# Performance work log

Hardware: AMD Instinct MI355X
Metric: run time of the kernel (lower is better)

Reference implementation:

```python
"""Bidirectional hybrid encoder trunk: interleaved mLSTM / multi-scale pooling token mixers with squared-ReLU MLP channel mixers.

Layer i uses token mixer (i mod 2): 0 = bidirectional mLSTM matrix memory (chunkwise-parallel, stabilised),
1 = multi-scale centred pooling mixer (PoolFormer style). Every layer: x += mixer(RMSNorm(x)); x += MLP(RMSNorm(x)).
A final RMSNorm is applied.

Inputs:  x (BATCH, SEQ, D_MODEL) float32 plus the parameters built in setup_inputs().
Output:  (BATCH, SEQ, D_MODEL).
"""
import jax, jax.numpy as jnp
from jax import lax
import numpy as np

D_MODEL = 1024
BATCH = 8
SEQ = 2048
DEPTH = 2

N_MIXERS = 2
N_MLSTM_LAYERS = (DEPTH + 1) // 2
N_POOL_LAYERS = DEPTH // 2
MLSTM_HEADS = 8
MLSTM_DV = D_MODEL // MLSTM_HEADS
MLSTM_DQK = MLSTM_DV // 2
MLSTM_CHUNK = 64
GATE_SOFTCAP = 15.0
MLSTM_IN_COLS = 2 * MLSTM_HEADS * MLSTM_DQK + 2 * MLSTM_HEADS * MLSTM_DV + 4 * MLSTM_HEADS
POOL_WINDOWS = (2, 4, 8, 16)
POOL_GROUPS = len(POOL_WINDOWS)
POOL_GROUP_DIM = D_MODEL // POOL_GROUPS
D_FF = 4 * D_MODEL
EPS = 1e-6


def _rmsnorm(x, g):
    xf = x.astype(jnp.float32)
    y = xf * lax.rsqrt(jnp.mean(xf * xf, axis=-1, keepdims=True) + EPS)
    return (y * g.astype(jnp.float32)).astype(x.dtype)


def _mlstm_chunkwise(q, k, v, log_i, log_f):
    """One-direction stabilised mLSTM in chunkwise-parallel form.
    q, k: (B,H,S,dk); v: (B,H,S,dv); log_i, log_f: (B,H,S). All float32.
    C_t = f_t C_{t-1} + i_t k_t v_t^T, n_t = f_t n_{t-1} + i_t k_t,
    h_t = (C_t^T q_t) / max(|n_t . q_t|, 1), with running-max stabiliser m.
    """
    B, H, S, dk = q.shape
    dv = v.shape[-1]
    L = MLSTM_CHUNK
    nc = S // L

    def to_chunks(t):
        return jnp.moveaxis(t.reshape((B, H, nc, L) + t.shape[3:]), 2, 0)

    xs = tuple(to_chunks(t) for t in (q, k, v, log_i, log_f))
    lower = jnp.tril(jnp.ones((L, L), dtype=bool))

    def step(carry, inp):
        C, n, m = carry
        qj, kj, vj, ij, fj = inp
        b = jnp.cumsum(fj, axis=-1)
        d = b[..., :, None] - b[..., None, :] + ij[..., None, :]
        d = jnp.where(lower, d, -jnp.inf)
        m_inter = b + m[..., None]
        m_t = jnp.maximum(m_inter, jnp.max(d, axis=-1))
        s = jnp.einsum('bhtd,bhsd->bhts', qj, kj) * jnp.exp(d - m_t[..., None])
        sc = jnp.exp(m_inter - m_t)
        num = jnp.einsum('bhts,bhsv->bhtv', s, vj) + sc[..., None] * jnp.einsum('bhtd,bhdv->bhtv', qj, C)
        den = jnp.sum(s, axis=-1) + sc * jnp.einsum('bhtd,bhd->bht', qj, n)
        h = num / jnp.maximum(jnp.abs(den), jnp.exp(-m_t))[..., None]
        b_last = b[..., -1]
        g = b_last[..., None] - b + ij
        m_new = jnp.maximum(b_last + m, jnp.max(g, axis=-1))
        decay = jnp.exp(b_last + m - m_new)
        wk = jnp.exp(g - m_new[..., None])
        C_new = decay[..., None, None] * C + jnp.einsum('bhs,bhsd,bhsv->bhdv', wk, kj, vj)
        n_new = decay[..., None] * n + jnp.einsum('bhs,bhsd->bhd', wk, kj)
        return (C_new, n_new, m_new), h

    init = (jnp.zeros((B, H, dk, dv), jnp.float32),
            jnp.zeros((B, H, dk), jnp.float32),
            jnp.zeros((B, H), jnp.float32))
    _, hc = lax.scan(step, init, xs)
    return jnp.moveaxis(hc, 0, 2).reshape(B, H, S, dv)


def _mlstm_mixer(u, w_in, gate_b, head_g, w_out):
    B, S, _ = u.shape
    H, dk, dv = MLSTM_HEADS, MLSTM_DQK, MLSTM_DV
    proj = u @ w_in
    cuts = [H * dk, 2 * H * dk, 2 * H * dk + H * dv, 2 * H * dk + 2 * H * dv]
    q, k, v, o, gates = jnp.split(proj, cuts, axis=-1)

    def heads(t, d):
        return t.reshape(B, S, H, d).transpose(0, 2, 1, 3).astype(jnp.float32)

    q = heads(q, dk) * (dk ** -0.5)
    k = heads(k, dk)
    v = heads(v, dv)
    g = gates.astype(jnp.float32) + gate_b.astype(jnp.float32)
    g = GATE_SOFTCAP * jnp.tanh(g / GATE_SOFTCAP)
    g = g.reshape(B, S, 4, H).transpose(2, 0, 3, 1)
    h_fwd = _mlstm_chunkwise(q, k, v, g[0], jax.nn.log_sigmoid(g[1]))

    def flip(t):
        return jnp.flip(t, axis=2)

    h_bwd = flip(_mlstm_chunkwise(flip(q), flip(k), flip(v), flip(g[2]), flip(jax.nn.log_sigmoid(g[3]))))
    h = h_fwd + h_bwd
    h = h * lax.rsqrt(jnp.mean(h * h, axis=-1, keepdims=True) + EPS)
    h = h.transpose(0, 2, 1, 3).reshape(B, S, H * dv) * head_g.astype(jnp.float32)
    h = (h * jax.nn.sigmoid(o.astype(jnp.float32))).astype(u.dtype)
    return h @ w_out


def _centred_mean(a, w):
    """Mean over positions [t - w//2, t + w - w//2) clipped to the sequence (valid-count average). a: (B,S,C)."""
    B, S, C = a.shape
    csum = jnp.concatenate([jnp.zeros((B, 1, C), jnp.float32),
                            jnp.cumsum(a.astype(jnp.float32), axis=1)], axis=1)
    t = np.arange(S)
    lo = np.clip(t - w // 2, 0, S)
    hi = np.clip(t + w - w // 2, 0, S)
    count = (hi - lo).astype(np.float32)
    return (csum[:, hi] - csum[:, lo]) / count[None, :, None]


def _pool_mixer(u, w_in, w_group, w_out, scale):
    B, S, _ = u.shape
    a = u @ w_in
    groups = jnp.split(a, POOL_GROUPS, axis=-1)
    pooled = jnp.stack([_centred_mean(gp, w) - gp.astype(jnp.float32)
                        for gp, w in zip(groups, POOL_WINDOWS)], axis=2)
    mixed = jnp.einsum('bsgc,gcd->bsgd', pooled.astype(u.dtype), w_group).reshape(B, S, D_MODEL)
    return (mixed @ w_out) * scale


def _mlp(u, w1, w2):
    return jnp.square(jax.nn.relu(u @ w1)) @ w2


def setup_inputs(seed: int = 0) -> dict:
    key = jax.random.key(seed)
    ks = jax.random.split(key, 16)
    D = D_MODEL

    def nrm(k, shape, fan_in):
        return jax.random.normal(k, shape, jnp.float32) * (fan_in ** -0.5)

    def gain(k, shape):
        return 1.0 + 0.02 * jax.random.normal(k, shape, jnp.float32)

    x = jax.random.normal(ks[0], (BATCH, SEQ, D), jnp.float32)
    mix_norm_g = gain(ks[1], (DEPTH, D))
    mlp_norm_g = gain(ks[2], (DEPTH, D))
    mlstm_w_in = nrm(ks[3], (N_MLSTM_LAYERS, D, MLSTM_IN_COLS), D)
    f_base = jnp.linspace(3.0, 6.0, MLSTM_HEADS, dtype=jnp.float32)
    zero = jnp.zeros_like(f_base)
    base = jnp.stack([zero, f_base, zero, f_base])[None]
    mlstm_gate_b = (base + 0.1 * jax.random.normal(ks[4], (N_MLSTM_LAYERS, 4, MLSTM_HEADS), jnp.float32)
                    ).reshape(N_MLSTM_LAYERS, 4 * MLSTM_HEADS)
    mlstm_head_g = gain(ks[5], (N_MLSTM_LAYERS, MLSTM_HEADS * MLSTM_DV))
    mlstm_w_out = nrm(ks[6], (N_MLSTM_LAYERS, MLSTM_HEADS * MLSTM_DV, D), MLSTM_HEADS * MLSTM_DV)
    pool_w_in = nrm(ks[7], (N_POOL_LAYERS, D, D), D)
    pool_w_group = nrm(ks[8], (N_POOL_LAYERS, POOL_GROUPS, POOL_GROUP_DIM, POOL_GROUP_DIM), POOL_GROUP_DIM)
    pool_w_out = nrm(ks[9], (N_POOL_LAYERS, D, D), D)
    pool_scale = gain(ks[10], (N_POOL_LAYERS, D))
    mlp_w1 = nrm(ks[11], (DEPTH, D, D_FF), D)
    mlp_w2 = nrm(ks[12], (DEPTH, D_FF, D), D_FF)
    final_norm_g = gain(ks[13], (D,))
    return {'x': x, 'mix_norm_g': mix_norm_g, 'mlp_norm_g': mlp_norm_g,
            'mlstm_w_in': mlstm_w_in, 'mlstm_gate_b': mlstm_gate_b, 'mlstm_head_g': mlstm_head_g,
            'mlstm_w_out': mlstm_w_out, 'pool_w_in': pool_w_in, 'pool_w_group': pool_w_group,
            'pool_w_out': pool_w_out, 'pool_scale': pool_scale, 'mlp_w1': mlp_w1, 'mlp_w2': mlp_w2,
            'final_norm_g': final_norm_g}


def reference(x, mix_norm_g, mlp_norm_g, mlstm_w_in, mlstm_gate_b, mlstm_head_g, mlstm_w_out,
              pool_w_in, pool_w_group, pool_w_out, pool_scale, mlp_w1, mlp_w2, final_norm_g):
    for i in range(DEPTH):
        j = i // N_MIXERS
        u = _rmsnorm(x, mix_norm_g[i])
        if i % N_MIXERS == 0:
            x = x + _mlstm_mixer(u, mlstm_w_in[j], mlstm_gate_b[j], mlstm_head_g[j], mlstm_w_out[j])
        else:
            x = x + _pool_mixer(u, pool_w_in[j], pool_w_group[j], pool_w_out[j], pool_scale[j])
        u = _rmsnorm(x, mlp_norm_g[i])
        x = x + _mlp(u, mlp_w1[i], mlp_w2[i])
    return _rmsnorm(x, final_norm_g)
```

## Files before the change

### kernel.hip

```cpp
#include <hip/hip_runtime.h>
#include <hip/hip_cooperative_groups.h>
#include <cstdio>
#include <cstdint>
namespace cg = cooperative_groups;
#ifndef EXP
#define EXP 0
#endif

#define LAS __attribute__((address_space(3)))
typedef unsigned short bf16_t;
typedef short bf16x8 __attribute__((ext_vector_type(8)));
typedef float f32x4 __attribute__((ext_vector_type(4)));
typedef unsigned u32x4 __attribute__((ext_vector_type(4)));
typedef unsigned u32x2 __attribute__((ext_vector_type(2)));

constexpr int D = 1024, BATCH = 8, SEQ = 2048, M = BATCH * SEQ, NH = 8, DK = 64, DV = 128, FF = 4096;
constexpr int NIN = 3104, NQKVO = 3072;
constexpr float EPS = 1e-6f, SOFTCAP = 15.0f;

constexpr size_t MiB = 1u << 20;
constexpr size_t WS_WIN = 2 * MiB, WS_WO = 9 * MiB, WS_PIN = 11 * MiB, WS_WG = 13 * MiB, WS_PO = 14 * MiB;
constexpr size_t WS_W1 = 16 * MiB  , WS_W2 = 32 * MiB  ;
constexpr size_t WS_U = 48 * MiB;
constexpr size_t WS_BIG = 80 * MiB;
// ... 161 lines not shown
#undef PG8_SA
#undef PG8_SB
#undef PG8_STAGE
#undef PG8_LDA
#undef PG8_LDB
#undef PG8_MMA
#undef PG8_WAIT_V
#undef PG8_WAIT_L
#undef PG8_BAR
#undef PG8_SCHED
}
}


#define XB_TMO      128
#define XB_XCNT(j)  (256  + 64 * (j))
#define XB_XSUB(j)  (1280 + 64 * (j))
#define XB_XGEN(j)  (2304 + 64 * (j))
#define XB_TOP      3328
#define XB_TOPGEN   3392
#define XCD_BAR_WORDS 3456
#define XB_SPIN_CAP (1u << 18)
__device__ __forceinline__ unsigned xb_ld(unsigned* p)              { return __hip_atomic_load(p, __ATOMIC_RELAXED, __HIP_MEMORY_SCOPE_AGENT); }
__device__ __forceinline__ unsigned xb_add(unsigned* p, unsigned v) { return __hip_atomic_fetch_add(p, v, __ATOMIC_RELAXED, __HIP_MEMORY_SCOPE_AGENT); }
__device__ __forceinline__ unsigned xb_xcc_id() { return (unsigned)__builtin_amdgcn_s_getreg((3 << 11) | 20) & 0xFu; }
#define XB_SPIN(cond, bar) do { unsigned _sp = 0; while (cond) { __builtin_amdgcn_s_sleep(1); \
    if ((++_sp & 255u) == 0u) { if (xb_ld(&(bar)[XB_TMO])) break; if (_sp > XB_SPIN_CAP) { atomicAdd(&(bar)[XB_TMO], 1u); break; } } } } while (0)
struct XcdBarrier { unsigned* bar; unsigned x; volatile LAS unsigned* st; };
__device__ __forceinline__ XcdBarrier xcd_barrier_post(unsigned* bar, volatile LAS unsigned* st) {
    XcdBarrier b; b.bar = bar; b.x = xb_xcc_id(); b.st = st;
    if (threadIdx.x == 0) (void)xb_add(&bar[XB_XCNT(b.x)], 1u);
    return b;
}
__device__ __forceinline__ void xcd_barrier_complete(unsigned* bar, unsigned x, unsigned& nloc, unsigned& nx) {
    const unsigned G = gridDim.x * gridDim.y * gridDim.z;
    unsigned sum, cnt, mine, sp = 0u;
    for (;;) {
        sum = 0u; cnt = 0u; mine = 0u;
#pragma unroll
        for (unsigned j = 0; j < 16; ++j) { const unsigned c = xb_ld(&bar[XB_XCNT(j)]); sum += c; cnt += (c > 0u) ? 1u : 0u; mine = (j == x) ? c : mine; }
        if (sum == G) break;
        __builtin_amdgcn_s_sleep(1);
        if ((++sp & 255u) == 0u) { if (xb_ld(&bar[XB_TMO])) break; if (sp > XB_SPIN_CAP) { atomicAdd(&bar[XB_TMO], 1u); break; } }
    }
    nloc = mine > 0u ? mine : 1u; nx = cnt > 0u ? cnt : 1u;
}
__device__ __forceinline__ void xcd_barrier(unsigned* const bbar, volatile LAS unsigned* const bst) {
    asm volatile("s_waitcnt vmcnt(0)" ::: "memory");
    __syncthreads();
    if (threadIdx.x == 0) {
        unsigned* bar = bbar; const unsigned bx = xb_xcc_id();
        __builtin_amdgcn_s_waitcnt(0);
        unsigned nloc = bst[0], nx = bst[1];
        if (nloc == 0u) { xcd_barrier_complete(bar, bx, nloc, nx); bst[0] = nloc; bst[1] = nx; }
        const unsigned old = xb_add(&bar[XB_XSUB(bx)], 1u);
        const unsigned gen = old / nloc;
        if (old + 1u == (gen + 1u) * nloc) {
            __builtin_amdgcn_fence(__ATOMIC_RELEASE, "agent");
            asm volatile("s_waitcnt vmcnt(0)" ::: "memory");
            const unsigned og = xb_add(&bar[XB_TOP], 1u);
            const unsigned tg = og / nx;
            if (og + 1u == (tg + 1u) * nx) xb_add(&bar[XB_TOPGEN], 1u);
            else XB_SPIN(xb_ld(&bar[XB_TOPGEN]) == tg, bar);
            __builtin_amdgcn_fence(__ATOMIC_ACQUIRE, "agent");
            xb_add(&bar[XB_XGEN(bx)], 1u);
            asm volatile("s_waitcnt vmcnt(0)" ::: "memory");
        } else {
            XB_SPIN(xb_ld(&bar[XB_XGEN(bx)]) == gen, bar);
            __builtin_amdgcn_fence(__ATOMIC_ACQUIRE, "agent");
            asm volatile("s_waitcnt vmcnt(0)" ::: "memory");
        }
    }
    __syncthreads();
}

__device__ __forceinline__ float wave_sum(float v) {
#pragma unroll
    for (int o = 1; o < 64; o <<= 1) v += __shfl_xor(v, o);
    return v;
}
__device__ __forceinline__ float wave_incl_sum(float v, int lane) {
#pragma unroll
    for (int o = 1; o < 64; o <<= 1) { const float t = __shfl_up(v, o); if (lane >= o) v += t; }
    return v;
}
__device__ __forceinline__ float wave_incl_max(float v, int lane) {
#pragma unroll
    for (int o = 1; o < 64; o <<= 1) { const float t = __shfl_up(v, o); if (lane >= o) v = fmaxf(v, t); }
    return v;
}

__device__ __forceinline__ void transpose_item(const float* W, int K, int N, bf16_t* WT, LAS float* scr, int item, int lane, const float* kgain = nullptr) {
    const int nblk = N / 32, kb = item / nblk, nb = item % nblk, k0 = 64 * kb, n0 = 32 * nb;
#pragma unroll
    for (int i = 0; i < 32; ++i) { const int kk = 2 * i + (lane >> 5); const float gk = kgain ? kgain[k0 + kk] : 1.f; scr[kk * 33 + (lane & 31)] = W[(size_t)(k0 + kk) * N + n0 + (lane & 31)] * gk; }
    asm volatile("s_waitcnt lgkmcnt(0)" ::: "memory");
    const int c = lane & 7;
#pragma unroll
    for (int j = 0; j < 4; ++j) { const int n = (lane >> 3) + 8 * j; const LAS float* s = scr + (8 * c) * 33 + n;
        u32x4 o; o.x = cvt_pk_bf16(s[0 * 33], s[1 * 33]); o.y = cvt_pk_bf16(s[2 * 33], s[3 * 33]); o.z = cvt_pk_bf16(s[4 * 33], s[5 * 33]); o.w = cvt_pk_bf16(s[6 * 33], s[7 * 33]);
        *(u32x4*)(WT + (size_t)(n0 + n) * K + k0 + 8 * c) = o; }
    asm volatile("s_waitcnt lgkmcnt(0)" ::: "memory");
}

__device__ __forceinline__ void rms_row_bf16(const float* xrow, const float* g, bf16_t* orow, int lane) {
    const f32x4* xr = (const f32x4*)xrow + lane; const f32x4* gr = (const f32x4*)g + lane;
    f32x4 v[4]; float s = 0.f;
#pragma unroll
    for (int j = 0; j < 4; ++j) { v[j] = xr[64 * j]; s += (v[j].x * v[j].x + v[j].y * v[j].y) + (v[j].z * v[j].z + v[j].w * v[j].w); }
    const float r = 1.0f / sqrtf(wave_sum(s) * (1.f / D) + EPS);
    u32x2* o8 = (u32x2*)orow + lane;
#pragma unroll
    for (int j = 0; j < 4; ++j) { const f32x4 gg = gr[64 * j]; u32x2 w; w.x = cvt_pk_bf16(v[j].x * r * gg.x, v[j].y * r * gg.y); w.y = cvt_pk_bf16(v[j].z * r * gg.z, v[j].w * r * gg.w); o8[64 * j] = w; }
}
__device__ __forceinline__ void rms_row_f32(const float* xrow, const float* g, float* orow, int lane) {
    const f32x4* xr = (const f32x4*)xrow + lane; const f32x4* gr = (const f32x4*)g + lane;
    f32x4 v[4]; float s = 0.f;
#pragma unroll
    for (int j = 0; j < 4; ++j) { v[j] = xr[64 * j]; s += (v[j].x * v[j].x + v[j].y * v[j].y) + (v[j].z * v[j].z + v[j].w * v[j].w); }
    const float r = 1.0f / sqrtf(wave_sum(s) * (1.f / D) + EPS);
    f32x4* o = (f32x4*)orow + lane;
#pragma unroll
    for (int j = 0; j < 4; ++j) { const f32x4 gg = gr[64 * j]; o[64 * j] = v[j] * r * gg; }
}


template <int W, int T> __device__ __forceinline__ void pool_run(const bf16_t* src, bf16_t* dst, int t0) {
    constexpr int H = W / 2, NR = T + W - 1;
    u32x4 r[NR];
    const bf16_t* p0 = src + ((long)t0 - H) * D;
#pragma unroll
    for (int k = 0; k < NR; ++k) r[k] = *(const u32x4*)(p0 + (size_t)k * D);
#pragma unroll
    for (int k = 0; k < NR; ++k) { const int t = t0 - H + k; if (k < H || k >= T + H) { const bool ok = (t >= 0) && (t < SEQ); r[k] = ok ? r[k] : (u32x4){0u, 0u, 0u, 0u}; } }
    float s[8];
#pragma unroll
    for (int e = 0; e < 8; ++e) s[e] = 0.f;
#pragma unroll
    for (int k = 0; k < W; ++k) { s[0] += bf_lo(r[k].x); s[1] += bf_hi(r[k].x); s[2] += bf_lo(r[k].y); s[3] += bf_hi(r[k].y); s[4] += bf_lo(r[k].z); s[5] += bf_hi(r[k].z); s[6] += bf_lo(r[k].w); s[7] += bf_hi(r[k].w); }
#pragma unroll
    for (int i = 0; i < T; ++i) {
        const int t = t0 + i; const int lo = max(t - H, 0), hi = min(t + H, SEQ); const float ic = 1.0f / (float)(hi - lo);
        const u32x4 v = r[i + H]; u32x4 o;
        o.x = cvt_pk_bf16(s[0] * ic - bf_lo(v.x), s[1] * ic - bf_hi(v.x)); o.y = cvt_pk_bf16(s[2] * ic - bf_lo(v.y), s[3] * ic - bf_hi(v.y));
        o.z = cvt_pk_bf16(s[4] * ic - bf_lo(v.z), s[5] * ic - bf_hi(v.z)); o.w = cvt_pk_bf16(s[6] * ic - bf_lo(v.w), s[7] * ic - bf_hi(v.w));
        *(u32x4*)(dst + (size_t)t * D) = o;
        if (i + 1 < T) { const u32x4 a = r[i + W], d = r[i];
            s[0] += bf_lo(a.x) - bf_lo(d.x); s[1] += bf_hi(a.x) - bf_hi(d.x); s[2] += bf_lo(a.y) - bf_lo(d.y); s[3] += bf_hi(a.y) - bf_hi(d.y);
            s[4] += bf_lo(a.z) - bf_lo(d.z); s[5] += bf_hi(a.z) - bf_hi(d.z); s[6] += bf_lo(a.w) - bf_lo(d.w); s[7] += bf_hi(a.w) - bf_hi(d.w); }
    }
}

constexpr int LS = 72;
constexpr int ML_Q = 0, ML_K = 9216, ML_KWT = 18432, ML_VT = 27648, ML_CT = 39168, ML_END = 50688;

__device__ __forceinline__ void mlstm_phase(LAS unsigned char* lds, const bf16_t* QKVO, const float* Gt, float* HF, float* HB, int tid, int lane, int wave) {
    const int fr = lane & 15, fq = lane >> 4, tt = wave & 3, vs = wave >> 2;
    LAS bf16_t* Qs = (LAS bf16_t*)(lds + ML_Q); LAS bf16_t* Ks = (LAS bf16_t*)(lds + ML_K); LAS bf16_t* KwT = (LAS bf16_t*)(lds + ML_KWT);
    LAS bf16_t* VT = (LAS bf16_t*)(lds + ML_VT); LAS bf16_t* CT = (LAS bf16_t*)(lds + ML_CT);
    for (int item = blockIdx.x; item < 256; item += gridDim.x) {
        const int vh = item & 1, dir = (item >> 1) & 1, h = (item >> 2) & 7, b = item >> 5;
        const bf16_t* qb = QKVO + (size_t)b * SEQ * NQKVO + h * DK + 8 * wave;
        const bf16_t* kb = qb + 512;
        const bf16_t* vb = QKVO + (size_t)b * SEQ * NQKVO + 1024 + h * DV + vh * 64 + 8 * wave;
        const float* gi = Gt + (size_t)b * SEQ * 32 + (2 * dir) * 8 + h; const float* gf = gi + 8;
        float* Hout = (dir ? HB : HF) + (size_t)b * SEQ * D + h * DV + vh * 64;
        __syncthreads();
        for (int idx = tid; idx < 16 * 64; idx += 512) { const int r = 64 + (idx >> 6), c = idx & 63; VT[r * LS + c] = (r == 64) ? (bf16_t)0x3F80 : (bf16_t)0; }
        f32x4 accC[3];
#pragma unroll
        for (int i = 0; i < 3; ++i) accC[i] = (f32x4){0.f, 0.f, 0.f, 0.f};
        float m = 0.f;
        int pos = dir ? (SEQ - 1 - lane) : lane;
        u32x4 q16 = *(const u32x4*)(qb + (size_t)pos * NQKVO), k16 = *(const u32x4*)(kb + (size_t)pos * NQKVO), v16 = *(const u32x4*)(vb + (size_t)pos * NQKVO);
        float li = gi[(size_t)pos * 32], lf = gf[(size_t)pos * 32];
        for (int j = 0; j < SEQ / 64; ++j) {
            const float bcs = wave_incl_sum(lf, lane);
            const float a = li - bcs;
            const float cm = wave_incl_max(a, lane);
            const float Mv = fmaxf(m, cm);
            const float b_last = __shfl(bcs, 63), M63 = __shfl(Mv, 63);
            const float decay = __expf(m - M63);
            const float wk = __expf(a - M63);
            *(LAS u32x4*)(Qs + lane * LS + 8 * wave) = q16;
            *(LAS u32x4*)(Ks + lane * LS + 8 * wave) = k16;
            {
                const unsigned kk[4] = {k16.x, k16.y, k16.z, k16.w}, vv[4] = {v16.x, v16.y, v16.z, v16.w};
#pragma unroll
                for (int e = 0; e < 4; ++e) {
                    const unsigned kw = cvt_pk_bf16(bf_lo(kk[e]) * wk, bf_hi(kk[e]) * wk);
                    KwT[(8 * wave + 2 * e) * LS + lane] = (bf16_t)(kw & 0xffffu); KwT[(8 * wave + 2 * e + 1) * LS + lane] = (bf16_t)(kw >> 16);
                    VT[(8 * wave + 2 * e) * LS + lane] = (bf16_t)(vv[e] & 0xffffu); VT[(8 * wave + 2 * e + 1) * LS + lane] = (bf16_t)(vv[e] >> 16);
                }
            }
            {
                const int nvt = vs ? 2 : 3, vt0 = vs ? 3 : 0;
#pragma unroll
                for (int vi = 0; vi < 3; ++vi) if (vi < nvt) {
                    u32x2 w; w.x = cvt_pk_bf16(accC[vi][0], accC[vi][1]); w.y = cvt_pk_bf16(accC[vi][2], accC[vi][3]);
                    *(LAS u32x2*)(CT + (16 * (vt0 + vi) + fr) * LS + 16 * tt + 4 * fq) = w; }
            }
            __syncthreads();
            u32x4 q16n = q16, k16n = k16, v16n = v16; float lin = li, lfn = lf;
            if (j + 1 < SEQ / 64) {
                const int pn = dir ? (SEQ - 1 - (64 * (j + 1) + lane)) : (64 * (j + 1) + lane);
                q16n = *(const u32x4*)(qb + (size_t)pn * NQKVO); k16n = *(const u32x4*)(kb + (size_t)pn * NQKVO); v16n = *(const u32x4*)(vb + (size_t)pn * NQKVO);
                lin = gi[(size_t)pn * 32]; lfn = gf[(size_t)pn * 32];
            }
            bf16x8 qf[2];
            qf[0] = *(const LAS bf16x8*)(Qs + (16 * tt + fr) * LS + 8 * fq); qf[1] = *(const LAS bf16x8*)(Qs + (16 * tt + fr) * LS + 32 + 8 * fq);
            const float Mt = __shfl(Mv, 16 * tt + fr), bt = __shfl(bcs, 16 * tt + fr);
            float p[4][4];
#pragma unroll
            for (int st = 0; st < 4; ++st) {
                f32x4 s4 = (f32x4){0.f, 0.f, 0.f, 0.f};
                if (st <= tt) {
                    const bf16x8 kf0 = *(const LAS bf16x8*)(Ks + (16 * st + fr) * LS + 8 * fq), kf1 = *(const LAS bf16x8*)(Ks + (16 * st + fr) * LS + 32 + 8 * fq);
                    s4 = __builtin_amdgcn_mfma_f32_16x16x32_bf16(kf0, qf[0], s4, 0, 0, 0);
                    s4 = __builtin_amdgcn_mfma_f32_16x16x32_bf16(kf1, qf[1], s4, 0, 0, 0);
                }
#pragma unroll
                for (int i = 0; i < 4; ++i) {
                    const int sidx = 16 * st + 4 * fq + i;
                    const float as = __shfl(a, sidx);
                    const float w = (sidx <= 16 * tt + fr) ? __expf(as - Mt) : 0.f;
                    p[st][i] = s4[i] * w;
                }
            }
            bf16x8 pb[2];
#pragma unroll
            for (int kk2 = 0; kk2 < 2; ++kk2) {
                u32x4 w; w.x = cvt_pk_bf16(p[2 * kk2][0], p[2 * kk2][1]); w.y = cvt_pk_bf16(p[2 * kk2][2], p[2 * kk2][3]);
                w.z = cvt_pk_bf16(p[2 * kk2 + 1][0], p[2 * kk2 + 1][1]); w.w = cvt_pk_bf16(p[2 * kk2 + 1][2], p[2 * kk2 + 1][3]);
                pb[kk2] = __builtin_bit_cast(bf16x8, w);
            }
            const float sc = __expf(m - Mt);
            f32x4 num[3];
#pragma unroll
            for (int vi = 0; vi < 3; ++vi) {
                const int vt = (vi < 2) ? (2 * vs + vi) : 4;
                f32x4 a1 = (f32x4){0.f, 0.f, 0.f, 0.f}, a2 = (f32x4){0.f, 0.f, 0.f, 0.f};
#pragma unroll
                for (int kk2 = 0; kk2 < 2; ++kk2) {
                    const u32x2 lo = *(const LAS u32x2*)(VT + (16 * vt + fr) * LS + 32 * kk2 + 4 * fq), hi = *(const LAS u32x2*)(VT + (16 * vt + fr) * LS + 32 * kk2 + 16 + 4 * fq);
                    const u32x4 vv = (u32x4){lo.x, lo.y, hi.x, hi.y};
                    a1 = __builtin_amdgcn_mfma_f32_16x16x32_bf16(__builtin_bit_cast(bf16x8, vv), pb[kk2], a1, 0, 0, 0);
                    const bf16x8 cf = *(const LAS bf16x8*)(CT + (16 * vt + fr) * LS + 32 * kk2 + 8 * fq);
                    a2 = __builtin_amdgcn_mfma_f32_16x16x32_bf16(cf, qf[kk2], a2, 0, 0, 0);
                }
                num[vi] = a1 + a2 * sc;
            }
            const float den = __shfl(num[2][0], fr);
            const float inv = 1.0f / fmaxf(fabsf(den), __expf(-(bt + Mt)));
            {
                const int tl = 64 * j + 16 * tt + fr; const int post = dir ? (SEQ - 1 - tl) : tl;
#pragma unroll
                for (int vi = 0; vi < 2; ++vi) *(f32x4*)(Hout + (size_t)post * D + 16 * (2 * vs + vi) + 4 * fq) = num[vi] * inv;
            }
            {
                const int nvt = vs ? 2 : 3, vt0 = vs ? 3 : 0;
                const bf16x8 kf0 = *(const LAS bf16x8*)(KwT + (16 * tt + fr) * LS + 8 * fq), kf1 = *(const LAS bf16x8*)(KwT + (16 * tt + fr) * LS + 32 + 8 * fq);
#pragma unroll
                for (int vi = 0; vi < 3; ++vi) if (vi < nvt) {
                    const bf16x8 vf0 = *(const LAS bf16x8*)(VT + (16 * (vt0 + vi) + fr) * LS + 8 * fq), vf1 = *(const LAS bf16x8*)(VT + (16 * (vt0 + vi) + fr) * LS + 32 + 8 * fq);
                    f32x4 c = accC[vi] * decay;
                    c = __builtin_amdgcn_mfma_f32_16x16x32_bf16(kf0, vf0, c, 0, 0, 0);
                    c = __builtin_amdgcn_mfma_f32_16x16x32_bf16(kf1, vf1, c, 0, 0, 0);
                    accC[vi] = c; }
            }
            m = b_last + M63;
            __syncthreads();
            q16 = q16n; k16 = k16n; v16 = v16n; li = lin; lf = lfn;
        }
    }
}

struct Params {
    const float* x; const float* mix_g; const float* mlp_g; const float* w_in; const float* gate_b; const float* head_g; const float* w_out;
    const float* pw_in; const float* pw_group; const float* pw_out; const float* p_scale; const float* w1; const float* w2; const float* fin_g;
    float* out; unsigned char* ws;
};
constexpr int LDS_BYTES = 147456;

__global__ void __launch_bounds__(512, 2) fwd_kernel(Params p) {
    extern __shared__ __attribute__((aligned(16))) unsigned char lds_raw[];
    LAS unsigned char* lds = (LAS unsigned char*)lds_raw;
    cg::grid_group grid = cg::this_grid();
    if (p.ws == nullptr) grid.sync();
    volatile LAS unsigned* MISC = (volatile LAS unsigned*)(lds + 131072 + 320);
    if (threadIdx.x < 32) MISC[threadIdx.x] = 0u;
    __syncthreads();
    if (threadIdx.x == 0) (void)xb_add((unsigned*)p.ws + 4096 + XB_XCNT(xb_xcc_id()), 1u);
#if EXP == 2
#define GSYNC() do { xcd_barrier((unsigned*)p.ws + 4096, MISC + 8); xcd_barrier((unsigned*)p.ws + 4096, MISC + 8); } while (0)
#else
#define GSYNC() xcd_barrier((unsigned*)p.ws + 4096, MISC + 8)
#endif
    const int G = gridDim.x, NGW = G * 8;
#define LANE_INIT int tid = threadIdx.x; asm volatile("" : "+v"(tid)); const int lane = tid & 63, wave = __builtin_amdgcn_readfirstlane(tid >> 6), gw = blockIdx.x * 8 + wave; (void)gw; (void)lane;
    unsigned char* ws = p.ws;
    bf16_t* WinT = (bf16_t*)(ws + WS_WIN); bf16_t* WoT = (bf16_t*)(ws + WS_WO); bf16_t* PinT = (bf16_t*)(ws + WS_PIN); bf16_t* WgB = (bf16_t*)(ws + WS_WGB); bf16_t* PoT = (bf16_t*)(ws + WS_PO);
    bf16_t* WcT = (bf16_t*)(ws + WS_WCT); bf16_t* W1T = (bf16_t*)(ws + WS_W1); bf16_t* W2T = (bf16_t*)(ws + WS_W2);
    bf16_t* U = (bf16_t*)(ws + WS_U); bf16_t* XB = (bf16_t*)(ws + WS_XB); bf16_t* QKVO = (bf16_t*)(ws + WS_QKVO); float* Gt = (float*)(ws + WS_G); float* HB = (float*)(ws + WS_HB); float* HF = p.out;
    bf16_t* H1 = (bf16_t*)(ws + WS_H1); bf16_t* PA = (bf16_t*)(ws + WS_PA); bf16_t* PL = (bf16_t*)(ws + WS_PL);
    float* SS = (float*)(ws + WS_SS);
    float* XR = p.out;

    for (int rep = 0; rep < (EXP == 4 ? 2 : 1); ++rep) {
        LANE_INIT
        LAS float* scr = (LAS float*)(lds + wave * 16384);
        constexpr int I_IN = (D / 64) * (NIN / 32), I_SQ = (D / 64) * (D / 32), I_1 = (D / 64) * (FF / 32), I_2 = (FF / 64) * (D / 32);
        constexpr int NITEMS = I_IN + 3 * I_SQ + 2 * I_1 + 2 * I_2;
        for (int it = gw; it < NITEMS; it += NGW) {
            int r = it;
            if (r < I_IN) { transpose_item(p.w_in, D, NIN, WinT, scr, r, lane, p.mix_g); continue; } r -= I_IN;
            if (r < I_SQ) { transpose_item(p.w_out, D, D, WoT, scr, r, lane); continue; } r -= I_SQ;
            if (r < I_SQ) { transpose_item(p.pw_in, D, D, PinT, scr, r, lane, p.mix_g + D); continue; } r -= I_SQ;
            if (r < I_SQ) { transpose_item(p.pw_out, D, D, PoT, scr, r, lane); continue; } r -= I_SQ;
            if (r < 2 * I_1) { const int l = r / I_1; transpose_item(p.w1 + (size_t)l * D * FF, D, FF, W1T + (size_t)l * D * FF, scr, r % I_1, lane, p.mlp_g + (size_t)l * D); continue; } r -= 2 * I_1;
            { const int l = r / I_2; transpose_item(p.w2 + (size_t)l * D * FF, FF, D, W2T + (size_t)l * D * FF, scr, r % I_2, lane); }
        }
        for (int i = blockIdx.x * 512 + tid; i < 4 * 256 * 256 / 4; i += G * 512) {
            const f32x4 v = *((const f32x4*)p.pw_group + i); u32x2 w; w.x = cvt_pk_bf16(v.x, v.y); w.y = cvt_pk_bf16(v.z, v.w); *((u32x2*)WgB + i) = w; }
        for (int i = blockIdx.x * 512 + tid; i < 4 * M; i += G * 512) SS[M + i] = 0.f;
        for (int mrow = 2 * gw; mrow < M; mrow += 2 * NGW) {
            const f32x4* xr = (const f32x4*)(p.x + (size_t)mrow * D) + lane; u32x2* o8 = (u32x2*)(U + (size_t)mrow * D) + lane; float sq0 = 0.f, sq1 = 0.f;
            f32x4 v[8];
#pragma unroll
            for (int j = 0; j < 8; ++j) v[j] = xr[64 * j];
#pragma unroll
            for (int j = 0; j < 8; ++j) { const float q = (v[j].x * v[j].x + v[j].y * v[j].y) + (v[j].z * v[j].z + v[j].w * v[j].w); if (j < 4) sq0 += q; else sq1 += q;
                u32x2 w; w.x = cvt_pk_bf16(v[j].x, v[j].y); w.y = cvt_pk_bf16(v[j].z, v[j].w); o8[64 * j] = w; }
            sq0 = wave_sum(sq0); sq1 = wave_sum(sq1); if (lane == 0) { SS[mrow] = sq0; SS[mrow + 1] = sq1; }
        }
    }
    GSYNC();

    {
        { pg8::Gemm g{U, WinT, M, NQKVO, D, D, D, 0}; pg8::StaticOrder S; S.init(M, NQKVO, G, (int)blockIdx.x);
          pg8::EpiBf16<0> E{QKVO, NQKVO, 2, 0.125f, SS};
          pg8::gemm_phase(lds, g, S, E); }
        { pg8::Gemm g{PoT, WgB, D, D, 256, D, 256, 256}; pg8::StaticOrder S; S.init(D, D, G, (int)(G - 1 - blockIdx.x));
          pg8::EpiBf16<0> E{WcT, D, 0, 1.f, nullptr};
          pg8::gemm_phase(lds, g, S, E); }
        LANE_INIT
        const int fr = lane & 15, fq = lane >> 4, kh = wave >> 2;
        for (int rep = 0; rep < (EXP == 8 ? 2 : 1); ++rep)
        for (int jb = blockIdx.x; jb < M / 64; jb += G) {
            const int tok0 = jb * 64 + (wave & 3) * 16;
            const bf16_t* ap0 = WinT + (size_t)(NQKVO + fr) * D + 8 * fq + kh * 512; const bf16_t* ap1 = ap0 + 16 * D; const bf16_t* bp = U + (size_t)(tok0 + fr) * D + 8 * fq + kh * 512;
            f32x4 acc0 = (f32x4){0.f, 0.f, 0.f, 0.f}, acc1 = (f32x4){0.f, 0.f, 0.f, 0.f};
#pragma unroll 8
            for (int ks = 0; ks < 16; ++ks) {
                const bf16x8 a0 = *(const bf16x8*)(ap0 + 32 * ks), a1 = *(const bf16x8*)(ap1 + 32 * ks), bb = *(const bf16x8*)(bp + 32 * ks);
                acc0 = __builtin_amdgcn_mfma_f32_16x16x32_bf16(a0, bb, acc0, 0, 0, 0);
                acc1 = __builtin_amdgcn_mfma_f32_16x16x32_bf16(a1, bb, acc1, 0, 0, 0);
            }
            LAS f32x4* red = (LAS f32x4*)lds + ((wave & 3) * 64 + lane) * 2;
            if (kh == 1) { red[0] = acc0; red[1] = acc1; }
            __syncthreads();
            if (kh == 0) {
                acc0 += red[0]; acc1 += red[1];
                const float rr = 1.0f / sqrtf(SS[tok0 + fr] * (1.f / D) + EPS);
#pragma unroll
                for (int nt = 0; nt < 2; ++nt) {
                    const int n0 = 16 * nt + 4 * fq; const f32x4 bias = *(const f32x4*)(p.gate_b + n0);
                    f32x4 gv = (nt ? acc1 : acc0) * rr + bias;
                    const bool isf = ((n0 >> 3) & 1) != 0;
#pragma unroll
                    for (int e = 0; e < 4; ++e) { float t = SOFTCAP * tanhf(gv[e] * (1.0f / SOFTCAP)); if (isf) t = fminf(t, 0.f) - log1pf(expf(-fabsf(t))); gv[e] = t; }
                    *(f32x4*)(Gt + (size_t)(tok0 + fr) * 32 + n0) = gv;
                }
            }
            __syncthreads();
        }
    }
    GSYNC();

    { LANE_INIT mlstm_phase(lds, QKVO, Gt, HF, HB, tid, lane, wave); }
#if EXP == 1
    GSYNC(); { LANE_INIT mlstm_phase(lds, QKVO, Gt, HF, HB, tid, lane, wave); }
#endif
    GSYNC();

    { LANE_INIT
    for (int rep = 0; rep < (EXP == 6 ? 2 : 1); ++rep)
    for (int row = gw; row < M; row += NGW) {
#pragma unroll
        for (int jj = 0; jj < 4; ++jj) {
            const int c = 4 * lane + 256 * jj;
            const f32x4 hf = *(const f32x4*)(HF + (size_t)row * D + c), hb = *(const f32x4*)(HB + (size_t)row * D + c);
            const f32x4 hh = hf + hb;
            float ss = (hh.x * hh.x + hh.y * hh.y) + (hh.z * hh.z + hh.w * hh.w);
#pragma unroll
            for (int o = 1; o < 32; o <<= 1) ss += __shfl_xor(ss, o);
            const float r = 1.0f / sqrtf(ss * (1.f / DV) + EPS);
            const u32x2 ov = *(const u32x2*)(QKVO + (size_t)row * NQKVO + 2048 + c);
            const f32x4 hg = *(const f32x4*)(p.head_g + c);
            const float o0 = bf_lo(ov.x), o1 = bf_hi(ov.x), o2 = bf_lo(ov.y), o3 = bf_hi(ov.y);
            const float y0 = hh.x * r * hg.x / (1.f + __expf(-o0)), y1 = hh.y * r * hg.y / (1.f + __expf(-o1));
            const float y2 = hh.z * r * hg.z / (1.f + __expf(-o2)), y3 = hh.w * r * hg.w / (1.f + __expf(-o3));
            u32x2 w; w.x = cvt_pk_bf16(y0, y1); w.y = cvt_pk_bf16(y2, y3);
            *(u32x2*)(U + (size_t)row * D + c) = w;
        }
    } }
    GSYNC();

    {
        pg8::Gemm g{U, WoT, M, D, D, D, D, 0}; pg8::StaticOrder S; S.init(M, D, G, (int)blockIdx.x);
        pg8::EpiResF32 E{p.x, XR, D, nullptr, XB, SS + M};
        pg8::gemm_phase(lds, g, S, E);
#if EXP == 3
        pg8::EpiResF32 E2{p.x, (float*)(ws + WS_BIG), D, nullptr, (bf16_t*)(ws + WS_BIG + 64 * MiB), SS + 5 * M};
        pg8::gemm_phase(lds, g, S, E2);
#endif
    }
    GSYNC();

#define PHASE_PTRS unsigned char* wsp = p.ws; asm volatile("" : "+s"(wsp)); float* XRp = p.out; asm volatile("" : "+s"(XRp)); float* SSp = (float*)(wsp + WS_SS); (void)SSp; (void)XRp;
    for (int layer = 0; layer < 2; ++layer) {
        if (layer == 1) {
            {
                PHASE_PTRS
                pg8::Gemm g{(bf16_t*)(wsp + WS_XB), (bf16_t*)(wsp + WS_PIN), M, D, D, D, D, 0}; pg8::StaticOrder S; S.init(M, D, G, (int)blockIdx.x);
                pg8::EpiBf16<0> E{(bf16_t*)(wsp + WS_PA), D, 0, 1.f, SSp + 2 * M};
                pg8::gemm_phase(lds, g, S, E);
            }
            GSYNC();
            { LANE_INIT PHASE_PTRS
            for (int rep = 0; rep < (EXP == 7 ? 2 : 1); ++rep)
            for (int wt = gw; wt < 2048; wt += NGW) {
                const int rp = wt & 63, gidx = (wt >> 6) & 3, b = wt >> 8;
                const int t0 = (2 * rp + (lane >> 5)) * 16;
                const bf16_t* src = (const bf16_t*)(wsp + WS_PA) + (size_t)b * SEQ * D + gidx * 256 + 8 * (lane & 31);
                bf16_t* dst = (bf16_t*)(wsp + WS_PL) + (size_t)b * SEQ * D + gidx * 256 + 8 * (lane & 31);
                if (gidx == 0) pool_run<2, 16>(src, dst, t0); else if (gidx == 1) pool_run<4, 16>(src, dst, t0); else if (gidx == 2) pool_run<8, 16>(src, dst, t0); else { pool_run<16, 8>(src, dst, t0); pool_run<16, 8>(src, dst, t0 + 8); }
            } }
            GSYNC();
            {
                PHASE_PTRS
                pg8::Gemm g{(bf16_t*)(wsp + WS_PL), (bf16_t*)(wsp + WS_WCT), M, D, D, D, D, 0}; pg8::StaticOrder S; S.init(M, D, G, (int)blockIdx.x);
                pg8::EpiResF32 E{XRp, XRp, D, p.p_scale, (bf16_t*)(wsp + WS_XB), SSp + 3 * M};
                pg8::gemm_phase(lds, g, S, E);
            }
            GSYNC();
        }
        {
            PHASE_PTRS
            pg8::Gemm g{(bf16_t*)(wsp + WS_XB), (bf16_t*)(wsp + WS_W1) + (size_t)layer * D * FF, M, FF, D, D, D, 0}; pg8::StaticOrder S; S.init(M, FF, G, (int)blockIdx.x);
            pg8::EpiBf16<2> E{(bf16_t*)(wsp + WS_H1), FF, 0, 1.f, SSp + (size_t)(layer ? 3 : 1) * M};
            pg8::gemm_phase(lds, g, S, E);
#if EXP == 5
            pg8::gemm_phase(lds, g, S, E);
#endif
        }
        GSYNC();
        {
            PHASE_PTRS
            pg8::Gemm g{(bf16_t*)(wsp + WS_H1), (bf16_t*)(wsp + WS_W2) + (size_t)layer * D * FF, M, D, FF, FF, FF, 0}; pg8::StaticOrder S; S.init(M, D, G, (int)blockIdx.x);
            pg8::EpiResF32 E{XRp, XRp, D, nullptr, layer ? nullptr : (bf16_t*)(wsp + WS_XB), SSp + (size_t)(layer ? 4 : 2) * M};
            pg8::gemm_phase(lds, g, S, E);
        }
        GSYNC();
    }
    { LANE_INIT
      for (int mrow = gw; mrow < M; mrow += NGW) {
          const float r = 1.0f / sqrtf(SS[4 * M + mrow] * (1.f / D) + EPS);
          f32x4* xr = (f32x4*)(p.out + (size_t)mrow * D) + lane; const f32x4* gr = (const f32x4*)p.fin_g + lane;
#pragma unroll
          for (int j = 0; j < 4; ++j) xr[64 * j] = xr[64 * j] * r * gr[64 * j];
      } }
}

extern "C" void kernel_launch(void* const* d_in, const int* in_sizes, int n_in, void* d_out, int out_size, void* d_ws, size_t ws_size, hipStream_t stream) {
    static int grid_blocks = 0;
    if (grid_blocks == 0) {
        int dev = 0, cus = 0, per_cu = 0;
        hipGetDevice(&dev);
        hipDeviceGetAttribute(&cus, hipDeviceAttributeMultiprocessorCount, dev);
        hipFuncSetAttribute((const void*)fwd_kernel, hipFuncAttributeMaxDynamicSharedMemorySize, LDS_BYTES);
        hipOccupancyMaxActiveBlocksPerMultiprocessor(&per_cu, (const void*)fwd_kernel, 512, LDS_BYTES);
        if (per_cu < 1) per_cu = 1;
        if (per_cu > 1) per_cu = 1;
        grid_blocks = cus * per_cu;
        if (ws_size < WS_END) { fprintf(stderr, "kernel_launch: workspace too small (%zu < %zu)\n", ws_size, (size_t)WS_END); grid_blocks = -1; }
    }
    if (grid_blocks < 0) return;
    Params p{};
    p.x = (const float*)d_in[0]; p.mix_g = (const float*)d_in[1]; p.mlp_g = (const float*)d_in[2]; p.w_in = (const float*)d_in[3]; p.gate_b = (const float*)d_in[4];
    p.head_g = (const float*)d_in[5]; p.w_out = (const float*)d_in[6]; p.pw_in = (const float*)d_in[7]; p.pw_group = (const float*)d_in[8]; p.pw_out = (const float*)d_in[9];
    p.p_scale = (const float*)d_in[10]; p.w1 = (const float*)d_in[11]; p.w2 = (const float*)d_in[12]; p.fin_g = (const float*)d_in[13];
    p.out = (float*)d_out; p.ws = (unsigned char*)d_ws;
    if (hipMemsetAsync(d_ws, 0, 65536, stream) != hipSuccess) { fprintf(stderr, "kernel_launch: memset of the barrier words failed\n"); return; }
    void* args[] = {&p};
    hipError_t e = hipLaunchCooperativeKernel((const void*)fwd_kernel, dim3(grid_blocks), dim3(512), args, LDS_BYTES, stream);
    if (e != hipSuccess) fprintf(stderr, "cooperative launch failed: %s (grid %d)\n", hipGetErrorString(e), grid_blocks);
}
```

Before: 1.096 ms.

## Double-buffer mLSTM chunk LDS, precompute gate scans, store H in bf16

```diff
diff --git a/kernel.hip b/kernel.hip
--- a/kernel.hip
+++ b/kernel.hip
@@ -337,79 +337,87 @@
 }
 
 constexpr int LS = 72;
-constexpr int ML_Q = 0, ML_K = 9216, ML_KWT = 18432, ML_VT = 27648, ML_CT = 39168, ML_END = 50688;
-
-__device__ __forceinline__ void mlstm_phase(LAS unsigned char* lds, const bf16_t* QKVO, const float* Gt, float* HF, float* HB, int tid, int lane, int wave) {
+constexpr int ML_Q = 0, ML_K = 9216, ML_KWT = 18432, ML_VT = 27648, ML_CT = 39168, ML_BUFSZ = 50688, ML_TB = 2 * ML_BUFSZ, ML_END = ML_TB + 3 * SEQ * 4;
+static_assert(ML_END <= 131072, "mLSTM LDS map");
+#define ML_BAR() asm volatile("s_waitcnt lgkmcnt(0)\n\ts_barrier" ::: "memory")
+
+__device__ __forceinline__ void mlstm_phase(LAS unsigned char* lds, const bf16_t* QKVO, const float* Gt, bf16_t* HF, bf16_t* HB, int tid, int lane, int wave) {
     const int fr = lane & 15, fq = lane >> 4, tt = wave & 3, vs = wave >> 2;
-    LAS bf16_t* Qs = (LAS bf16_t*)(lds + ML_Q); LAS bf16_t* Ks = (LAS bf16_t*)(lds + ML_K); LAS bf16_t* KwT = (LAS bf16_t*)(lds + ML_KWT);
-    LAS bf16_t* VT = (LAS bf16_t*)(lds + ML_VT); LAS bf16_t* CT = (LAS bf16_t*)(lds + ML_CT);
+    LAS float* TBb = (LAS float*)(lds + ML_TB); LAS float* TBa = TBb + SEQ; LAS float* TBc = TBa + SEQ;
+    const int nvt = vs ? 2 : 3, vt0 = vs ? 3 : 0;
     for (int item = blockIdx.x; item < 256; item += gridDim.x) {
         const int vh = item & 1, dir = (item >> 1) & 1, h = (item >> 2) & 7, b = item >> 5;
         const bf16_t* qb = QKVO + (size_t)b * SEQ * NQKVO + h * DK + 8 * wave;
         const bf16_t* kb = qb + 512;
         const bf16_t* vb = QKVO + (size_t)b * SEQ * NQKVO + 1024 + h * DV + vh * 64 + 8 * wave;
         const float* gi = Gt + (size_t)b * SEQ * 32 + (2 * dir) * 8 + h; const float* gf = gi + 8;
-        float* Hout = (dir ? HB : HF) + (size_t)b * SEQ * D + h * DV + vh * 64;
+        bf16_t* Hout = (dir ? HB : HF) + (size_t)b * SEQ * D + h * DV + vh * 64;
         __syncthreads();
-        for (int idx = tid; idx < 16 * 64; idx += 512) { const int r = 64 + (idx >> 6), c = idx & 63; VT[r * LS + c] = (r == 64) ? (bf16_t)0x3F80 : (bf16_t)0; }
+        {
+            float liv[4], lfv[4];
+#pragma unroll
+            for (int c4 = 0; c4 < 4; ++c4) { const int pp = 64 * (wave + 8 * c4) + lane; const int pos = dir ? (SEQ - 1 - pp) : pp; liv[c4] = gi[(size_t)pos * 32]; lfv[c4] = gf[(size_t)pos * 32]; }
+#pragma unroll
+            for (int c4 = 0; c4 < 4; ++c4) { const int pp = 64 * (wave + 8 * c4) + lane;
+                const float bcs = wave_incl_sum(lfv[c4], lane); const float a = liv[c4] - bcs; const float cm = wave_incl_max(a, lane);
+                TBb[pp] = bcs; TBa[pp] = a; TBc[pp] = cm; }
+        }
+#pragma unroll
+        for (int bufi = 0; bufi < 2; ++bufi) { LAS bf16_t* VTi = (LAS bf16_t*)(lds + bufi * ML_BUFSZ + ML_VT);
+            for (int idx = tid; idx < 16 * 64; idx += 512) { const int r = 64 + (idx >> 6), c = idx & 63; VTi[r * LS + c] = (r == 64) ? (bf16_t)0x3F80 : (bf16_t)0; } }
         f32x4 accC[3];
 #pragma unroll
         for (int i = 0; i < 3; ++i) accC[i] = (f32x4){0.f, 0.f, 0.f, 0.f};
         float m = 0.f;
-        int pos = dir ? (SEQ - 1 - lane) : lane;
-        u32x4 q16 = *(const u32x4*)(qb + (size_t)pos * NQKVO), k16 = *(const u32x4*)(kb + (size_t)pos * NQKVO), v16 = *(const u32x4*)(vb + (size_t)pos * NQKVO);
-        float li = gi[(size_t)pos * 32], lf = gf[(size_t)pos * 32];
+        u32x4 q16, k16, v16;
+        { const int pos = dir ? (SEQ - 1 - lane) : lane;
+          q16 = *(const u32x4*)(qb + (size_t)pos * NQKVO); k16 = *(const u32x4*)(kb + (size_t)pos * NQKVO); v16 = *(const u32x4*)(vb + (size_t)pos * NQKVO); }
+        __syncthreads();
+#define ML_STAGE(jn, bufn, mcar) do { \
+            LAS unsigned char* bb_ = lds + (bufn) * ML_BUFSZ; \
+            LAS bf16_t* Qs_ = (LAS bf16_t*)(bb_ + ML_Q); LAS bf16_t* Ks_ = (LAS bf16_t*)(bb_ + ML_K); LAS bf16_t* KwT_ = (LAS bf16_t*)(bb_ + ML_KWT); LAS bf16_t* VT_ = (LAS bf16_t*)(bb_ + ML_VT); LAS bf16_t* CT_ = (LAS bf16_t*)(bb_ + ML_CT); \
+            const float wk_ = __expf(TBa[64 * (jn) + lane] - fmaxf((mcar), TBc[64 * (jn) + 63])); \
+            *(LAS u32x4*)(Qs_ + lane * LS + 8 * wave) = q16; \
+            *(LAS u32x4*)(Ks_ + lane * LS + 8 * wave) = k16; \
+            const unsigned kk_[4] = {k16.x, k16.y, k16.z, k16.w}, vv_[4] = {v16.x, v16.y, v16.z, v16.w}; \
+            _Pragma("unroll") for (int e = 0; e < 4; ++e) { \
+                const unsigned kw_ = cvt_pk_bf16(bf_lo(kk_[e]) * wk_, bf_hi(kk_[e]) * wk_); \
+                KwT_[(8 * wave + 2 * e) * LS + lane] = (bf16_t)(kw_ & 0xffffu); KwT_[(8 * wave + 2 * e + 1) * LS + lane] = (bf16_t)(kw_ >> 16); \
+                VT_[(8 * wave + 2 * e) * LS + lane] = (bf16_t)(vv_[e] & 0xffffu); VT_[(8 * wave + 2 * e + 1) * LS + lane] = (bf16_t)(vv_[e] >> 16); } \
+            _Pragma("unroll") for (int vi = 0; vi < 3; ++vi) if (vi < nvt) { \
+                u32x2 w_; w_.x = cvt_pk_bf16(accC[vi][0], accC[vi][1]); w_.y = cvt_pk_bf16(accC[vi][2], accC[vi][3]); \
+                *(LAS u32x2*)(CT_ + (16 * (vt0 + vi) + fr) * LS + 16 * tt + 4 * fq) = w_; } \
+        } while (0)
+        ML_STAGE(0, 0, m);
+        ML_BAR();
         for (int j = 0; j < SEQ / 64; ++j) {
-            const float bcs = wave_incl_sum(lf, lane);
-            const float a = li - bcs;
-            const float cm = wave_incl_max(a, lane);
-            const float Mv = fmaxf(m, cm);
-            const float b_last = __shfl(bcs, 63), M63 = __shfl(Mv, 63);
+            LAS unsigned char* bb = lds + (j & 1) * ML_BUFSZ;
+            LAS bf16_t* Qs = (LAS bf16_t*)(bb + ML_Q); LAS bf16_t* Ks = (LAS bf16_t*)(bb + ML_K); LAS bf16_t* KwT = (LAS bf16_t*)(bb + ML_KWT);
+            LAS bf16_t* VT = (LAS bf16_t*)(bb + ML_VT); LAS bf16_t* CT = (LAS bf16_t*)(bb + ML_CT);
+            if (j + 1 < SEQ / 64) {
+                const int pp = 64 * (j + 1) + lane; const int pn = dir ? (SEQ - 1 - pp) : pp;
+                q16 = *(const u32x4*)(qb + (size_t)pn * NQKVO); k16 = *(const u32x4*)(kb + (size_t)pn * NQKVO); v16 = *(const u32x4*)(vb + (size_t)pn * NQKVO);
+            }
+            const int base = 64 * j;
+            const float M63 = fmaxf(m, TBc[base + 63]), b_last = TBb[base + 63];
             const float decay = __expf(m - M63);
-            const float wk = __expf(a - M63);
-            *(LAS u32x4*)(Qs + lane * LS + 8 * wave) = q16;
-            *(LAS u32x4*)(Ks + lane * LS + 8 * wave) = k16;
-            {
-                const unsigned kk[4] = {k16.x, k16.y, k16.z, k16.w}, vv[4] = {v16.x, v16.y, v16.z, v16.w};
-#pragma unroll
-                for (int e = 0; e < 4; ++e) {
-                    const unsigned kw = cvt_pk_bf16(bf_lo(kk[e]) * wk, bf_hi(kk[e]) * wk);
-                    KwT[(8 * wave + 2 * e) * LS + lane] = (bf16_t)(kw & 0xffffu); KwT[(8 * wave + 2 * e + 1) * LS + lane] = (bf16_t)(kw >> 16);
-                    VT[(8 * wave + 2 * e) * LS + lane] = (bf16_t)(vv[e] & 0xffffu); VT[(8 * wave + 2 * e + 1) * LS + lane] = (bf16_t)(vv[e] >> 16);
-                }
-            }
-            {
-                const int nvt = vs ? 2 : 3, vt0 = vs ? 3 : 0;
-#pragma unroll
-                for (int vi = 0; vi < 3; ++vi) if (vi < nvt) {
-                    u32x2 w; w.x = cvt_pk_bf16(accC[vi][0], accC[vi][1]); w.y = cvt_pk_bf16(accC[vi][2], accC[vi][3]);
-                    *(LAS u32x2*)(CT + (16 * (vt0 + vi) + fr) * LS + 16 * tt + 4 * fq) = w; }
-            }
-            __syncthreads();
-            u32x4 q16n = q16, k16n = k16, v16n = v16; float lin = li, lfn = lf;
-            if (j + 1 < SEQ / 64) {
-                const int pn = dir ? (SEQ - 1 - (64 * (j + 1) + lane)) : (64 * (j + 1) + lane);
-                q16n = *(const u32x4*)(qb + (size_t)pn * NQKVO); k16n = *(const u32x4*)(kb + (size_t)pn * NQKVO); v16n = *(const u32x4*)(vb + (size_t)pn * NQKVO);
-                lin = gi[(size_t)pn * 32]; lfn = gf[(size_t)pn * 32];
-            }
+            const float Mt = fmaxf(m, TBc[base + 16 * tt + fr]), bt = TBb[base + 16 * tt + fr];
             bf16x8 qf[2];
             qf[0] = *(const LAS bf16x8*)(Qs + (16 * tt + fr) * LS + 8 * fq); qf[1] = *(const LAS bf16x8*)(Qs + (16 * tt + fr) * LS + 32 + 8 * fq);
-            const float Mt = __shfl(Mv, 16 * tt + fr), bt = __shfl(bcs, 16 * tt + fr);
             float p[4][4];
 #pragma unroll
             for (int st = 0; st < 4; ++st) {
-                f32x4 s4 = (f32x4){0.f, 0.f, 0.f, 0.f};
                 if (st <= tt) {
+                    f32x4 s4 = (f32x4){0.f, 0.f, 0.f, 0.f};
                     const bf16x8 kf0 = *(const LAS bf16x8*)(Ks + (16 * st + fr) * LS + 8 * fq), kf1 = *(const LAS bf16x8*)(Ks + (16 * st + fr) * LS + 32 + 8 * fq);
+                    const f32x4 a4 = *(const LAS f32x4*)(TBa + base + 16 * st + 4 * fq);
                     s4 = __builtin_amdgcn_mfma_f32_16x16x32_bf16(kf0, qf[0], s4, 0, 0, 0);
                     s4 = __builtin_amdgcn_mfma_f32_16x16x32_bf16(kf1, qf[1], s4, 0, 0, 0);
-                }
-#pragma unroll
-                for (int i = 0; i < 4; ++i) {
-                    const int sidx = 16 * st + 4 * fq + i;
-                    const float as = __shfl(a, sidx);
-                    const float w = (sidx <= 16 * tt + fr) ? __expf(as - Mt) : 0.f;
-                    p[st][i] = s4[i] * w;
+#pragma unroll
+                    for (int i = 0; i < 4; ++i) { const float w = (16 * st + 4 * fq + i <= 16 * tt + fr) ? __expf(a4[i] - Mt) : 0.f; p[st][i] = s4[i] * w; }
+                } else {
+#pragma unroll
+                    for (int i = 0; i < 4; ++i) p[st][i] = 0.f;
                 }
             }
             bf16x8 pb[2];
@@ -427,9 +435,11 @@
                 f32x4 a1 = (f32x4){0.f, 0.f, 0.f, 0.f}, a2 = (f32x4){0.f, 0.f, 0.f, 0.f};
 #pragma unroll
                 for (int kk2 = 0; kk2 < 2; ++kk2) {
-                    const u32x2 lo = *(const LAS u32x2*)(VT + (16 * vt + fr) * LS + 32 * kk2 + 4 * fq), hi = *(const LAS u32x2*)(VT + (16 * vt + fr) * LS + 32 * kk2 + 16 + 4 * fq);
-                    const u32x4 vv = (u32x4){lo.x, lo.y, hi.x, hi.y};
-                    a1 = __builtin_amdgcn_mfma_f32_16x16x32_bf16(__builtin_bit_cast(bf16x8, vv), pb[kk2], a1, 0, 0, 0);
+                    if (kk2 == 0 || tt >= 2) {
+                        const u32x2 lo = *(const LAS u32x2*)(VT + (16 * vt + fr) * LS + 32 * kk2 + 4 * fq), hi = *(const LAS u32x2*)(VT + (16 * vt + fr) * LS + 32 * kk2 + 16 + 4 * fq);
+                        const u32x4 vv = (u32x4){lo.x, lo.y, hi.x, hi.y};
+                        a1 = __builtin_amdgcn_mfma_f32_16x16x32_bf16(__builtin_bit_cast(bf16x8, vv), pb[kk2], a1, 0, 0, 0);
+                    }
                     const bf16x8 cf = *(const LAS bf16x8*)(CT + (16 * vt + fr) * LS + 32 * kk2 + 8 * fq);
                     a2 = __builtin_amdgcn_mfma_f32_16x16x32_bf16(cf, qf[kk2], a2, 0, 0, 0);
                 }
@@ -438,12 +448,12 @@
             const float den = __shfl(num[2][0], fr);
             const float inv = 1.0f / fmaxf(fabsf(den), __expf(-(bt + Mt)));
             {
-                const int tl = 64 * j + 16 * tt + fr; const int post = dir ? (SEQ - 1 - tl) : tl;
-#pragma unroll
-                for (int vi = 0; vi < 2; ++vi) *(f32x4*)(Hout + (size_t)post * D + 16 * (2 * vs + vi) + 4 * fq) = num[vi] * inv;
+                const int tl = base + 16 * tt + fr; const int post = dir ? (SEQ - 1 - tl) : tl;
+#pragma unroll
+                for (int vi = 0; vi < 2; ++vi) { const f32x4 o = num[vi] * inv; u32x2 w; w.x = cvt_pk_bf16(o[0], o[1]); w.y = cvt_pk_bf16(o[2], o[3]);
+                    *(u32x2*)(Hout + (size_t)post * D + 16 * (2 * vs + vi) + 4 * fq) = w; }
             }
             {
-                const int nvt = vs ? 2 : 3, vt0 = vs ? 3 : 0;
                 const bf16x8 kf0 = *(const LAS bf16x8*)(KwT + (16 * tt + fr) * LS + 8 * fq), kf1 = *(const LAS bf16x8*)(KwT + (16 * tt + fr) * LS + 32 + 8 * fq);
 #pragma unroll
                 for (int vi = 0; vi < 3; ++vi) if (vi < nvt) {
@@ -454,9 +464,10 @@
                     accC[vi] = c; }
             }
             m = b_last + M63;
-            __syncthreads();
-            q16 = q16n; k16 = k16n; v16 = v16n; li = lin; lf = lfn;
-        }
+            if (j + 1 < SEQ / 64) ML_STAGE(j + 1, (j + 1) & 1, m);
+            ML_BAR();
+        }
+#undef ML_STAGE
     }
 }
 
@@ -486,7 +497,7 @@
     unsigned char* ws = p.ws;
     bf16_t* WinT = (bf16_t*)(ws + WS_WIN); bf16_t* WoT = (bf16_t*)(ws + WS_WO); bf16_t* PinT = (bf16_t*)(ws + WS_PIN); bf16_t* WgB = (bf16_t*)(ws + WS_WGB); bf16_t* PoT = (bf16_t*)(ws + WS_PO);
     bf16_t* WcT = (bf16_t*)(ws + WS_WCT); bf16_t* W1T = (bf16_t*)(ws + WS_W1); bf16_t* W2T = (bf16_t*)(ws + WS_W2);
-    bf16_t* U = (bf16_t*)(ws + WS_U); bf16_t* XB = (bf16_t*)(ws + WS_XB); bf16_t* QKVO = (bf16_t*)(ws + WS_QKVO); float* Gt = (float*)(ws + WS_G); float* HB = (float*)(ws + WS_HB); float* HF = p.out;
+    bf16_t* U = (bf16_t*)(ws + WS_U); bf16_t* XB = (bf16_t*)(ws + WS_XB); bf16_t* QKVO = (bf16_t*)(ws + WS_QKVO); float* Gt = (float*)(ws + WS_G); bf16_t* HF = (bf16_t*)(ws + WS_HB); bf16_t* HB = (bf16_t*)(ws + WS_HB + 32 * MiB);
     bf16_t* H1 = (bf16_t*)(ws + WS_H1); bf16_t* PA = (bf16_t*)(ws + WS_PA); bf16_t* PL = (bf16_t*)(ws + WS_PL);
     float* SS = (float*)(ws + WS_SS);
     float* XR = p.out;
@@ -574,8 +585,8 @@
 #pragma unroll
         for (int jj = 0; jj < 4; ++jj) {
             const int c = 4 * lane + 256 * jj;
-            const f32x4 hf = *(const f32x4*)(HF + (size_t)row * D + c), hb = *(const f32x4*)(HB + (size_t)row * D + c);
-            const f32x4 hh = hf + hb;
+            const u32x2 hf = *(const u32x2*)(HF + (size_t)row * D + c), hb = *(const u32x2*)(HB + (size_t)row * D + c);
+            const f32x4 hh = (f32x4){bf_lo(hf.x) + bf_lo(hb.x), bf_hi(hf.x) + bf_hi(hb.x), bf_lo(hf.y) + bf_lo(hb.y), bf_hi(hf.y) + bf_hi(hb.y)};
             float ss = (hh.x * hh.x + hh.y * hh.y) + (hh.z * hh.z + hh.w * hh.w);
 #pragma unroll
             for (int o = 1; o < 32; o <<= 1) ss += __shfl_xor(ss, o);
```

Measured after the change: 1.048 ms. -4.4%, faster.
